# Performance work log

Hardware: AMD Instinct MI355X
Metric: run time of the kernel (lower is better)

## Reference

```python
"""Hybrid autoregressive decoder trunk: interleaved RG-LRU (Hawk/Griffin) and mLSTM (xLSTM) layers.

Each layer: macaron half-step SwiGLU FFN -> [token mixer head groups || 4-head cross-attention into memory]
from ONE combined input projection, concatenated, ONE output projection -> macaron half-step SwiGLU FFN.
Layer l uses mixer (l mod 2): 0 = RG-LRU, 1 = mLSTM. Final RMSNorm.

Inputs: x (BATCH, SEQ, D_MODEL) float32, mem (BATCH, MEM_LEN, D_MODEL) float32, per-layer parameters.
Output: (BATCH, SEQ, D_MODEL).
"""
import jax, jax.numpy as jnp
from jax import lax

D_MODEL = 1024
BATCH = 8
SEQ = 2048
DEPTH = 4

MEM_LEN = 256
N_MIXERS = 2
MIX_WIDTH = 3 * D_MODEL // 2
XA_HEADS = 4
XA_HEAD_DIM = D_MODEL // 8
XA_WIDTH = XA_HEADS * XA_HEAD_DIM
IN_WIDTH = 2 * MIX_WIDTH + XA_WIDTH
OUT_WIDTH = MIX_WIDTH + XA_WIDTH
CONV_WIDTH = 4
LRU_BLOCKS = 8
LRU_BS = MIX_WIDTH // LRU_BLOCKS
LRU_C = 8.0
ML_HEADS = 4
ML_HEAD_DIM = MIX_WIDTH // ML_HEADS
ML_QKV_BS = 4
ML_QKV_BLOCKS = MIX_WIDTH // ML_QKV_BS
ML_CHUNK = 64
D_FF = ((8 * D_MODEL // 3 + 127) // 128) * 128
N_A = (DEPTH + 1) // 2
N_B = DEPTH // 2
EPS = 1e-6


F32 = jnp.float32


def _rmsnorm(x, g):
    xf = x.astype(F32)
    y = xf * lax.rsqrt(jnp.mean(xf * xf, axis=-1, keepdims=True) + EPS)
    return (y * g.astype(F32)).astype(x.dtype)


def _swiglu(x, w_gate, w_up, w_down):
    return (jax.nn.silu(x @ w_gate) * (x @ w_up)) @ w_down


def _causal_dwconv(x, w, b):
    k_w, s = w.shape[0], x.shape[1]
    xp = jnp.pad(x, ((0, 0), (k_w - 1, 0), (0, 0)))
    y = b + xp[:, 0:s] * w[0]
    for j in range(1, k_w):
        y = y + xp[:, j:j + s] * w[j]
    return y


def _block_diag(x, w):
    b, s, _ = x.shape
    n, bi, bo = w.shape
    y = jnp.einsum('bsni,nio->bsno', x.reshape(b, s, n, bi), w)
    return y.reshape(b, s, n * bo)


def _rg_lru(x, w_r, b_r, w_i, b_i, lam):
    xf = x.astype(F32)
    r = jax.nn.sigmoid((_block_diag(x, w_r) + b_r).astype(F32))
    gi = jax.nn.sigmoid((_block_diag(x, w_i) + b_i).astype(F32))
    log_a = -LRU_C * r * jax.nn.softplus(-lam.astype(F32))
    a = jnp.exp(log_a)
    u = jnp.sqrt(-jnp.expm1(2.0 * log_a)) * (gi * xf)

    def combine(e1, e2):
        a1, b1 = e1
        a2, b2 = e2
        return a1 * a2, a2 * b1 + b2

    _, h = lax.associative_scan(combine, (a, u), axis=1)
    return h.astype(x.dtype)


def _mlstm_chunkwise(q, k, v, log_i, log_f):
    b, s, h, dh = q.shape
    nc = s // ML_CHUNK

    def to_chunks(t):
        return jnp.moveaxis(t.reshape(b, nc, ML_CHUNK, h, dh), (1, 3), (0, 2))

    def gate_chunks(t):
        return t.reshape(b, nc, ML_CHUNK, h).transpose(1, 0, 3, 2)

    causal = jnp.tril(jnp.ones((ML_CHUNK, ML_CHUNK), dtype=bool))

    def step(carry, inp):
        c_s, n_s, m = carry
        qc, kc, vc, ic, fc = inp
        bcum = jnp.cumsum(fc, axis=-1)
        dmat = bcum[..., :, None] - bcum[..., None, :] + ic[..., None, :]
        dmat = jnp.where(causal, dmat, -jnp.inf)
        inter = bcum + m[..., None]
        m_t = jnp.maximum(inter, jnp.max(dmat, axis=-1))
        w_intra = jnp.exp(dmat - m_t[..., None])
        w_inter = jnp.exp(inter - m_t)
        sc = jnp.einsum('bhtd,bhsd->bhts', qc, kc) * w_intra
        num = jnp.einsum('bhts,bhsd->bhtd', sc, vc) + w_inter[..., None] * jnp.einsum('bhvk,bhtk->bhtv', c_s, qc)
        den = jnp.sum(sc, axis=-1) + w_inter * jnp.einsum('bhk,bhtk->bht', n_s, qc)
        h_out = num / jnp.maximum(jnp.abs(den), jnp.exp(-m_t))[..., None]
        b_last = bcum[..., -1]
        g = b_last[..., None] - bcum + ic
        m_new = jnp.maximum(b_last + m, jnp.max(g, axis=-1))
        w_s = jnp.exp(g - m_new[..., None])
        decay = jnp.exp(b_last + m - m_new)
        c_new = decay[..., None, None] * c_s + jnp.einsum('bhsv,bhsk->bhvk', vc * w_s[..., None], kc)
        n_new = decay[..., None] * n_s + jnp.einsum('bhs,bhsk->bhk', w_s, kc)
        return (c_new, n_new, m_new), h_out

    init = (jnp.zeros((b, h, dh, dh), F32), jnp.zeros((b, h, dh), F32), jnp.zeros((b, h), F32))
    _, hs = lax.scan(step, init, (to_chunks(q), to_chunks(k), to_chunks(v), gate_chunks(log_i), gate_chunks(log_f)))
    return hs.transpose(1, 0, 3, 2, 4).reshape(b, s, h, dh)


def _lru_mixer(main, gate, conv_w, conv_b, w_r, b_r, w_i, b_i, lam):
    xc = _causal_dwconv(main, conv_w, conv_b)
    return _rg_lru(xc, w_r, b_r, w_i, b_i, lam) * jax.nn.gelu(gate, approximate=True)


def _mlstm_mixer(main, gate, conv_w, conv_b, w_q, w_k, w_v, w_gates, b_gates, ln_g, skip):
    b, s, _ = main.shape
    xc = jax.nn.silu(_causal_dwconv(main, conv_w, conv_b))
    q = _block_diag(xc, w_q)
    k = _block_diag(xc, w_k)
    v = _block_diag(main, w_v)
    g = (jnp.concatenate([q, k, v], axis=-1) @ w_gates + b_gates).astype(F32)
    log_i = g[..., :ML_HEADS]
    log_f = jax.nn.log_sigmoid(g[..., ML_HEADS:])

    def heads(t):
        return t.astype(F32).reshape(b, s, ML_HEADS, ML_HEAD_DIM)

    h = _mlstm_chunkwise(heads(q), heads(k) * (ML_HEAD_DIM ** -0.5), heads(v), log_i, log_f)
    mu = jnp.mean(h, axis=-1, keepdims=True)
    var = jnp.mean(jnp.square(h - mu), axis=-1, keepdims=True)
    h = ((h - mu) * lax.rsqrt(var + EPS)).reshape(b, s, MIX_WIDTH) * ln_g.astype(F32)
    h = h.astype(main.dtype)
    return (h + skip * xc) * jax.nn.silu(gate)


def _cross_attn(qx, mem_n, w_mem_kv):
    b, s, _ = qx.shape
    k_m, v_m = jnp.split(mem_n @ w_mem_kv, 2, axis=-1)
    q = qx.reshape(b, s, XA_HEADS, XA_HEAD_DIM).astype(F32)
    k_m = k_m.reshape(b, -1, XA_HEADS, XA_HEAD_DIM).astype(F32)
    v_m = v_m.reshape(b, -1, XA_HEADS, XA_HEAD_DIM).astype(F32)
    sc = jnp.einsum('bshd,bmhd->bhsm', q, k_m) * (XA_HEAD_DIM ** -0.5)
    p = jax.nn.softmax(sc, axis=-1)
    o = jnp.einsum('bhsm,bmhd->bshd', p, v_m)
    return o.reshape(b, s, XA_WIDTH).astype(qx.dtype)


def setup_inputs(seed: int = 0) -> dict:
    key = jax.random.key(seed)
    it = iter(jax.random.split(key, 40))

    def normal(shape, fan_in):
        return jax.random.normal(next(it), shape, F32) * (fan_in ** -0.5)

    def gain(shape):
        return 1.0 + 0.02 * jax.random.normal(next(it), shape, F32)

    def bias(shape, scale=0.02):
        return scale * jax.random.normal(next(it), shape, F32)

    u = jax.random.uniform(next(it), (N_A, MIX_WIDTH), F32, minval=0.9, maxval=0.999)
    a0 = u ** (1.0 / LRU_C)
    lru_lambda = jnp.log(a0) - jnp.log1p(-a0)
    b_ig = bias((N_B, ML_HEADS), 0.1)
    b_fg = jnp.linspace(3.0, 6.0, ML_HEADS, dtype=F32)[None, :] + bias((N_B, ML_HEADS), 0.01)

    return {
        'x': normal((BATCH, SEQ, D_MODEL), 1),
        'mem': normal((BATCH, MEM_LEN, D_MODEL), 1),
        'ffn1_norm': gain((DEPTH, D_MODEL)),
        'ffn1_w_gate': normal((DEPTH, D_MODEL, D_FF), D_MODEL),
        'ffn1_w_up': normal((DEPTH, D_MODEL, D_FF), D_MODEL),
        'ffn1_w_down': normal((DEPTH, D_FF, D_MODEL), D_FF),
        'mix_norm': gain((DEPTH, D_MODEL)),
        'w_in': normal((DEPTH, D_MODEL, IN_WIDTH), D_MODEL),
        'mem_norm': gain((DEPTH, D_MODEL)),
        'w_mem_kv': normal((DEPTH, D_MODEL, 2 * XA_WIDTH), D_MODEL),
        'w_out': normal((DEPTH, OUT_WIDTH, D_MODEL), OUT_WIDTH),
        'ffn2_norm': gain((DEPTH, D_MODEL)),
        'ffn2_w_gate': normal((DEPTH, D_MODEL, D_FF), D_MODEL),
        'ffn2_w_up': normal((DEPTH, D_MODEL, D_FF), D_MODEL),
        'ffn2_w_down': normal((DEPTH, D_FF, D_MODEL), D_FF),
        'lru_conv_w': normal((N_A, CONV_WIDTH, MIX_WIDTH), CONV_WIDTH),
        'lru_conv_b': bias((N_A, MIX_WIDTH)),
        'lru_w_r': normal((N_A, LRU_BLOCKS, LRU_BS, LRU_BS), LRU_BS),
        'lru_b_r': bias((N_A, MIX_WIDTH)),
        'lru_w_i': normal((N_A, LRU_BLOCKS, LRU_BS, LRU_BS), LRU_BS),
        'lru_b_i': bias((N_A, MIX_WIDTH)),
        'lru_lambda': lru_lambda,
        'ml_conv_w': normal((N_B, CONV_WIDTH, MIX_WIDTH), CONV_WIDTH),
        'ml_conv_b': bias((N_B, MIX_WIDTH)),
        'ml_w_q': normal((N_B, ML_QKV_BLOCKS, ML_QKV_BS, ML_QKV_BS), ML_QKV_BS),
        'ml_w_k': normal((N_B, ML_QKV_BLOCKS, ML_QKV_BS, ML_QKV_BS), ML_QKV_BS),
        'ml_w_v': normal((N_B, ML_QKV_BLOCKS, ML_QKV_BS, ML_QKV_BS), ML_QKV_BS),
        'ml_w_gates': normal((N_B, 3 * MIX_WIDTH, 2 * ML_HEADS), 3 * MIX_WIDTH),
        'ml_b_gates': jnp.concatenate([b_ig, b_fg], axis=-1),
        'ml_ln_g': gain((N_B, MIX_WIDTH)),
        'ml_skip': gain((N_B, MIX_WIDTH)),
        'final_norm': gain((D_MODEL,)),
    }


def reference(x, mem, ffn1_norm, ffn1_w_gate, ffn1_w_up, ffn1_w_down, mix_norm, w_in, mem_norm, w_mem_kv, w_out,
              ffn2_norm, ffn2_w_gate, ffn2_w_up, ffn2_w_down, lru_conv_w, lru_conv_b, lru_w_r, lru_b_r, lru_w_i,
              lru_b_i, lru_lambda, ml_conv_w, ml_conv_b, ml_w_q, ml_w_k, ml_w_v, ml_w_gates, ml_b_gates, ml_ln_g,
              ml_skip, final_norm):
    h = x
    for l in range(DEPTH):
        h = h + 0.5 * _swiglu(_rmsnorm(h, ffn1_norm[l]), ffn1_w_gate[l], ffn1_w_up[l], ffn1_w_down[l])
        u = _rmsnorm(h, mix_norm[l]) @ w_in[l]
        main = u[..., :MIX_WIDTH]
        gate = u[..., MIX_WIDTH:2 * MIX_WIDTH]
        qx = u[..., 2 * MIX_WIDTH:]
        j = l // N_MIXERS
        if l % N_MIXERS == 0:
            y = _lru_mixer(main, gate, lru_conv_w[j], lru_conv_b[j], lru_w_r[j], lru_b_r[j], lru_w_i[j],
                           lru_b_i[j], lru_lambda[j])
        else:
            y = _mlstm_mixer(main, gate, ml_conv_w[j], ml_conv_b[j], ml_w_q[j], ml_w_k[j], ml_w_v[j],
                             ml_w_gates[j], ml_b_gates[j], ml_ln_g[j], ml_skip[j])
        xa = _cross_attn(qx, _rmsnorm(mem, mem_norm[l]), w_mem_kv[l])
        h = h + jnp.concatenate([y, xa], axis=-1) @ w_out[l]
        h = h + 0.5 * _swiglu(_rmsnorm(h, ffn2_norm[l]), ffn2_w_gate[l], ffn2_w_up[l], ffn2_w_down[l])
    return _rmsnorm(h, final_norm)
```

## Files before the change

### kernel.hip

```cpp
#include <hip/hip_runtime.h>
#include <hip/hip_cooperative_groups.h>
#include <cstdio>
namespace cg = cooperative_groups;

#define PROBE_ML2_REP 1
#define LAS __attribute__((address_space(3)))
typedef unsigned short bf16_t;
typedef short bf16x8 __attribute__((ext_vector_type(8)));
typedef short s16x4 __attribute__((ext_vector_type(4)));
typedef float f32x4 __attribute__((ext_vector_type(4)));
typedef unsigned u32x4 __attribute__((ext_vector_type(4)));
typedef unsigned u32x2 __attribute__((ext_vector_type(2)));
typedef LAS unsigned char* lds_t;

constexpr int T_ = 16384, D_ = 1024, SEQ_ = 2048, NB_ = 8, FF_ = 2816, MIXW = 1536, INW = 3584, OUTW = 2048, MEMT = 2048;
constexpr float EPS_ = 1e-6f;
constexpr int NTHR = 512;
constexpr int LDS_BYTES = 152 * 1024;

constexpr size_t SZ_GU = (size_t)5632 * 1024 * 2, SZ_DN = (size_t)1024 * 2816 * 2, SZ_IN = (size_t)3584 * 1024 * 2, SZ_KV = (size_t)1024 * 1024 * 2, SZ_OUT = (size_t)1024 * 2048 * 2;
constexpr size_t WL_GU1 = 0, WL_D1 = WL_GU1 + SZ_GU, WL_IN = WL_D1 + SZ_DN, WL_KV = WL_IN + SZ_IN, WL_OUT = WL_KV + SZ_KV, WL_GU2 = WL_OUT + SZ_OUT, WL_D2 = WL_GU2 + SZ_GU, WL_LAYER = WL_D2 + SZ_DN;
constexpr size_t WS_WB = 0;
constexpr size_t WS_U = WS_WB + 4 * WL_LAYER;
constexpr size_t WS_XC = WS_U + (size_t)T_ * INW * 2;
constexpr size_t WS_HOUT = WS_XC + (size_t)T_ * MIXW * 2;
constexpr size_t WS_HB = WS_HOUT + (size_t)T_ * MIXW * 2;
constexpr size_t WS_MEMB = WS_HB + (size_t)T_ * D_ * 2;
constexpr size_t WS_KVM = WS_MEMB + (size_t)MEMT * D_ * 2;
constexpr size_t WS_G = WS_KVM + (size_t)MEMT * D_ * 2;
constexpr size_t WS_SS = WS_G + (size_t)T_ * 8 * 4;
constexpr size_t WS_SSM = WS_SS + (size_t)16 * T_ * 4;
constexpr size_t WS_BAR = WS_SSM + (size_t)MEMT * 16 * 4;
constexpr size_t WS_END = WS_BAR + 16384;

struct P {
    const float* in[32];
    float* out;
    unsigned char* ws;
    int ph_lo, ph_hi, coop, pad;
};
typedef const __attribute__((address_space(4))) P CP;

__device__ __forceinline__ unsigned cvt_pk_bf16(float lo, float hi) { unsigned r; asm("v_cvt_pk_bf16_f32 %0, %1, %2" : "=v"(r) : "v"(lo), "v"(hi)); return r; }
__device__ __forceinline__ float bflo(unsigned w) { return __uint_as_float(w << 16); }
__device__ __forceinline__ float bfhi(unsigned w) { return __uint_as_float(w & 0xffff0000u); }
__device__ __forceinline__ float bf2f(bf16_t b) { return __uint_as_float(((unsigned)b) << 16); }
__device__ __forceinline__ float frcp_(float x) { return __builtin_amdgcn_rcpf(x); }
__device__ __forceinline__ float sigmoidf_(float x) { return frcp_(1.0f + __expf(-x)); }
__device__ __forceinline__ float siluf_(float x) { return x * frcp_(1.0f + __expf(-x)); }
__device__ __forceinline__ float gelu_tanh_(float x) { const float u = 1.5957691216f * (x + 0.044715f * x * x * x); return x * frcp_(1.0f + __expf(-u)); }
__device__ __forceinline__ float softplusf_(float x) { return fmaxf(x, 0.f) + log1pf(__expf(-fabsf(x))); }
__device__ __forceinline__ float wave_sum(float v) {
#pragma unroll
    for (int d = 32; d >= 1; d >>= 1) v += __shfl_xor(v, d);
    return v;
}
template <class Tt> __device__ __forceinline__ Tt lds_ld(lds_t L, int off) { return *(const LAS Tt*)(L + off); }
template <class Tt> __device__ __forceinline__ void lds_st(lds_t L, int off, Tt v) { *(LAS Tt*)(L + off) = v; }
__device__ __forceinline__ bf16x8 tr_pair(lds_t L, int off0, int off1) {
    s16x4 a = __builtin_amdgcn_ds_read_tr16_b64_v4i16((LAS s16x4*)(L + off0));
    s16x4 b = __builtin_amdgcn_ds_read_tr16_b64_v4i16((LAS s16x4*)(L + off1));
    return __builtin_shufflevector(a, b, 0, 1, 2, 3, 4, 5, 6, 7);
}
__device__ __forceinline__ bf16x8 pack8(f32x4 a, f32x4 b) {
    u32x4 w; w.x = cvt_pk_bf16(a[0], a[1]); w.y = cvt_pk_bf16(a[2], a[3]); w.z = cvt_pk_bf16(b[0], b[1]); w.w = cvt_pk_bf16(b[2], b[3]);
    return __builtin_bit_cast(bf16x8, w);
}
__device__ __forceinline__ void st16_sc1(void* ptr, u32x4 v) { asm volatile("global_store_dwordx4 %0, %1, off sc1\n\ts_nop 2" :: "v"(ptr), "v"(v) : "memory"); }
#define MFMA16(a, b, c) __builtin_amdgcn_mfma_f32_16x16x32_bf16((a), (b), (c), 0, 0, 0)

#define XB_TMO      128
#define XB_XCNT(j)  (256  + 64 * (j))
#define XB_XSUB(j)  (1280 + 64 * (j))
#define XB_XGEN(j)  (2304 + 64 * (j))
#define XB_TOP      3328
#define XB_TOPGEN   3392
#define XCD_BAR_WORDS 3456
#define XB_SPIN_CAP (1u << 18)

__device__ __forceinline__ unsigned xb_ld(unsigned* p)              { return __hip_atomic_load(p, __ATOMIC_RELAXED, __HIP_MEMORY_SCOPE_AGENT); }
__device__ __forceinline__ unsigned xb_add(unsigned* p, unsigned v) { return __hip_atomic_fetch_add(p, v, __ATOMIC_RELAXED, __HIP_MEMORY_SCOPE_AGENT); }
__device__ __forceinline__ unsigned xb_xcc_id() { return (unsigned)__builtin_amdgcn_s_getreg((3 << 11) | 20) & 0xFu; }
#define XB_SPIN(cond, bar) do { unsigned _sp = 0; while (cond) { __builtin_amdgcn_s_sleep(1); \
    if ((++_sp & 255u) == 0u) { if (xb_ld(&(bar)[XB_TMO])) break; if (_sp > XB_SPIN_CAP) { atomicAdd(&(bar)[XB_TMO], 1u); break; } } } } while (0)

struct XcdBarrier {
    unsigned* bar; unsigned x;
    volatile LAS unsigned* st;
};

__device__ __forceinline__ XcdBarrier xcd_barrier_post(unsigned* bar, volatile LAS unsigned* st) {
    XcdBarrier b; b.bar = bar; b.x = xb_xcc_id(); b.st = st;
    if (threadIdx.x == 0) (void)xb_add(&bar[XB_XCNT(b.x)], 1u);
    return b;
}
__device__ __forceinline__ void xcd_barrier_complete(unsigned* bar, unsigned x, unsigned& nloc, unsigned& nx) {
    const unsigned G = gridDim.x * gridDim.y * gridDim.z;
    unsigned sum, cnt, mine, sp = 0u;
    for (;;) {
        sum = 0u; cnt = 0u; mine = 0u;
#pragma unroll
        for (unsigned j = 0; j < 16; ++j) { const unsigned c = xb_ld(&bar[XB_XCNT(j)]); sum += c; cnt += (c > 0u) ? 1u : 0u; mine = (j == x) ? c : mine; }
        if (sum == G) break;
        __builtin_amdgcn_s_sleep(1);
        if ((++sp & 255u) == 0u) { if (xb_ld(&bar[XB_TMO])) break; if (sp > XB_SPIN_CAP) { atomicAdd(&bar[XB_TMO], 1u); break; } }
    }
    nloc = mine > 0u ? mine : 1u; nx = cnt > 0u ? cnt : 1u;
}

__device__ __forceinline__ void xcd_barrier(const XcdBarrier& b) {
    asm volatile("s_waitcnt vmcnt(0)" ::: "memory");
    __syncthreads();
    if (threadIdx.x == 0) {
        unsigned* bar = b.bar;
        __builtin_amdgcn_s_waitcnt(0);
        unsigned nloc = b.st[0], nx = b.st[1];
        if (nloc == 0u) { xcd_barrier_complete(bar, b.x, nloc, nx); b.st[0] = nloc; b.st[1] = nx; }
        const unsigned old = xb_add(&bar[XB_XSUB(b.x)], 1u);
        const unsigned gen = old / nloc;
        if (old + 1u == (gen + 1u) * nloc) {
            __builtin_amdgcn_fence(__ATOMIC_RELEASE, "agent");
            asm volatile("s_waitcnt vmcnt(0)" ::: "memory");
            const unsigned og = xb_add(&bar[XB_TOP], 1u);
            const unsigned tg = og / nx;
            if (og + 1u == (tg + 1u) * nx) xb_add(&bar[XB_TOPGEN], 1u);
            else XB_SPIN(xb_ld(&bar[XB_TOPGEN]) == tg, bar);
            __builtin_amdgcn_fence(__ATOMIC_ACQUIRE, "agent");
            xb_add(&bar[XB_XGEN(b.x)], 1u);
            asm volatile("s_waitcnt vmcnt(0)" ::: "memory");
        } else {
            XB_SPIN(xb_ld(&bar[XB_XGEN(b.x)]) == gen, bar);
            __builtin_amdgcn_fence(__ATOMIC_ACQUIRE, "agent");
            asm volatile("s_waitcnt vmcnt(0)" ::: "memory");
        }
    }
    __syncthreads();
}


namespace pg8 {
constexpr int BM = 256, BK = 64, HALF = 128, HTB = HALF * BK * 2, NXCD = 8, WGM = 8;
__device__ __forceinline__ int lds_byte(int r, int c) { const int st = (r >> 4) * 2 + (c >> 5), rr = r & 15, cc = c & 31, ob = rr * 64 + cc * 2; return st * 1024 + (ob ^ (((ob >> 9) & 1) << 5)); }
__device__ __forceinline__ void stage_rc(int b, int& R, int& C) { const int st = b / 1024, sb = b % 1024, swz = sb ^ (((sb >> 9) & 1) << 5); R = (st >> 1) * 16 + swz / 64; C = (st & 1) * 32 + (swz % 64) / 2; }
__device__ __forceinline__ int perm32(int rho) { const int n = rho >> 4, i = rho & 15; return 8 * (i >> 2) + 4 * n + (i & 3); }
struct Unit { int pm, pn; };
struct Gemm { const bf16_t* A; const bf16_t* Bt; int M, N, K, lda; };
struct StaticOrder {
    int nM, nN, nwg, G, c;
    __device__ void init(int M, int N, int G_, int c_) { nM = M / BM; nN = N / BM; nwg = nM * nN; G = G_; c = c_; }
    __device__ bool next(int i, Unit& u) const {
        const long L = (long)i * G + c; if (L >= nwg) return false;
        int wgid = (int)L; { const int q = nwg / NXCD, r = nwg % NXCD, xcd = wgid % NXCD, off = wgid / NXCD; wgid = (xcd < r ? xcd * (q + 1) : r * (q + 1) + (xcd - r) * q) + off; }
        const int nig = WGM * nN, gid = wgid / nig, fm = gid * WGM, gsz = (nM - fm) < WGM ? (nM - fm) : WGM;
        u.pm = fm + ((wgid % nig) % gsz); u.pn = (wgid % nig) / gsz; return true;
    }
};

template <class Epi>
__device__ __forceinline__ void gemm_phase(lds_t lds, const Gemm g, const StaticOrder& S, const Epi& E) {
    int tid_ = threadIdx.x; asm volatile("" : "+v"(tid_)); const int tid = tid_, wid = __builtin_amdgcn_readfirstlane(tid >> 6), lane = tid & 63, wr = wid >> 2, wc = wid & 3, fr = lane & 15, fq = lane >> 4;
    const int K = g.K, nt = K / BK, lda = g.lda;
    unsigned voffA[2], voffB[2];
#pragma unroll
    for (int i = 0; i < 2; ++i) { int R, C; stage_rc(tid * 16 + i * 8192, R, C); const int Rb = Epi::PERM ? ((R & ~31) + perm32(R & 31)) : R;
        voffA[i] = (unsigned)(R * lda + C) * 2u; voffB[i] = (unsigned)(Rb * K + C) * 2u; }
    const size_t kstep = (size_t)(BK * 2);
    const size_t hstepA = (size_t)HALF * lda * 2, hstepB = (size_t)HALF * K * 2;
    const size_t tstepA = 2 * hstepA, tstepB = 2 * hstepB;
    const unsigned ldsw = (unsigned)wid * 1024u;
    const int aoff = lds_byte(wr * 64 + fr, fq * 8), boff = lds_byte(wc * 32 + fr, fq * 8);
#define PG8_SA(b, h) (((b) * 2 + (h)) * HTB)
#define PG8_SB(b, h) ((4 + (b) * 2 + (h)) * HTB)
#define PG8_STAGE(bufoff, gbase, voff) do { _Pragma("unroll") for (int _i = 0; _i < 2; ++_i) \
        __builtin_amdgcn_global_load_lds((const unsigned*)((const char*)(gbase) + (voff)[_i]), (LAS unsigned*)(lds + (bufoff) + ldsw + _i * 8192), 16, 0, 0); } while (0)
#define PG8_LDA(dst, b, h) do { _Pragma("unroll") for (int m = 0; m < 4; ++m) _Pragma("unroll") for (int k = 0; k < 2; ++k) dst[m][k] = *(const LAS bf16x8*)(lds + PG8_SA(b, h) + aoff + m * 2048 + k * 1024); } while (0)
#define PG8_LDB(dst, b, h) do { _Pragma("unroll") for (int n = 0; n < 2; ++n) _Pragma("unroll") for (int k = 0; k < 2; ++k) dst[n][k] = *(const LAS bf16x8*)(lds + PG8_SB(b, h) + boff + n * 2048 + k * 1024); } while (0)
#define PG8_MMA(ai, bj, At, Bt) do { __builtin_amdgcn_s_setprio(1); _Pragma("unroll") for (int m = 0; m < 4; ++m) _Pragma("unroll") for (int n = 0; n < 2; ++n) _Pragma("unroll") for (int k = 0; k < 2; ++k) \
        acc[ai][bj][m][n] = __builtin_amdgcn_mfma_f32_16x16x32_bf16(Bt[n][k], At[m][k], acc[ai][bj][m][n], 0, 0, 0); __builtin_amdgcn_s_setprio(0); } while (0)
#define PG8_WAIT_V(n) asm volatile("s_waitcnt vmcnt(" #n ")" ::: "memory")
#define PG8_WAIT_L(n) asm volatile("s_waitcnt lgkmcnt(" #n ")" ::: "memory")
#define PG8_BAR __builtin_amdgcn_s_barrier()
#define PG8_SCHED __builtin_amdgcn_sched_barrier(0)
    Unit cur, nxt; int ui = 0;
    if (!S.next(0, cur)) return;
    f32x4 acc[2][2][4][2];
    E.init(acc, cur, wr, wc, fr, fq);
    bf16x8 At[4][2], B0[2][2], B1[2][2];
    E.rowscales(lds, tid * 32, cur.pm, wr, fr, fq);
    const char* cA = (const char*)g.A + (size_t)cur.pm * tstepA; const char* cB = (const char*)g.Bt + (size_t)cur.pn * tstepB;
    PG8_STAGE(PG8_SB(0, 0), cB, voffB); PG8_STAGE(PG8_SA(0, 0), cA, voffA); PG8_STAGE(PG8_SB(0, 1), cB + hstepB, voffB); PG8_STAGE(PG8_SA(0, 1), cA + hstepA, voffA);
    if (wr == 1) PG8_BAR;
    PG8_WAIT_V(4); PG8_BAR;
    PG8_STAGE(PG8_SB(1, 0), cB + kstep, voffB); PG8_STAGE(PG8_SA(1, 0), cA + kstep, voffA); PG8_STAGE(PG8_SB(1, 1), cB + hstepB + kstep, voffB);
    PG8_WAIT_V(6); PG8_BAR;
    for (;;) {
        const bool has_next = S.next(ui + 1, nxt);
        const char* nA = has_next ? (const char*)g.A + (size_t)nxt.pm * tstepA : cA; const char* nB = has_next ? (const char*)g.Bt + (size_t)nxt.pn * tstepB : cB;
        for (int t = 0; t < nt; t += 2) {
            const bool last = (t == nt - 2);
            const char* a1 = cA + (size_t)(t + 1) * kstep;
            const char* a2 = last ? nA : cA + (size_t)(t + 2) * kstep; const char* b2 = last ? nB : cB + (size_t)(t + 2) * kstep;
            const char* a3 = a2 + kstep; const char* b3 = b2 + kstep;
            PG8_LDB(B0, 0, 0); PG8_SCHED; PG8_LDA(At, 0, 0); PG8_STAGE(PG8_SA(1, 1), a1 + hstepA, voffA);
            PG8_WAIT_L(8); PG8_BAR; PG8_WAIT_L(0); PG8_MMA(0, 0, At, B0); PG8_BAR; PG8_SCHED;
            PG8_LDB(B1, 0, 1); PG8_STAGE(PG8_SB(0, 0), b2, voffB);
            PG8_BAR; PG8_WAIT_L(0); PG8_MMA(0, 1, At, B1); PG8_BAR;
            PG8_LDA(At, 0, 1); PG8_STAGE(PG8_SA(0, 0), a2, voffA);
            PG8_BAR; PG8_WAIT_L(0); PG8_MMA(1, 0, At, B0); PG8_BAR; PG8_SCHED;
            PG8_STAGE(PG8_SB(0, 1), b2 + hstepB, voffB);
            PG8_WAIT_V(6); PG8_BAR; PG8_MMA(1, 1, At, B1); PG8_BAR;
            PG8_LDB(B0, 1, 0); PG8_SCHED; PG8_LDA(At, 1, 0); PG8_STAGE(PG8_SA(0, 1), a2 + hstepA, voffA);
            PG8_WAIT_L(8); PG8_BAR; PG8_WAIT_L(0); PG8_MMA(0, 0, At, B0); PG8_BAR; PG8_SCHED;
            PG8_LDB(B1, 1, 1); PG8_STAGE(PG8_SB(1, 0), b3, voffB);
            PG8_BAR; PG8_WAIT_L(0); PG8_MMA(0, 1, At, B1); PG8_BAR;
            PG8_LDA(At, 1, 1); PG8_STAGE(PG8_SA(1, 0), a3, voffA);
            PG8_BAR; PG8_WAIT_L(0); PG8_MMA(1, 0, At, B0); PG8_BAR; PG8_SCHED;
            PG8_STAGE(PG8_SB(1, 1), b3 + hstepB, voffB);
            PG8_WAIT_V(6); PG8_BAR; PG8_MMA(1, 1, At, B1); PG8_BAR;
        }
        E(acc, lds, tid * 32, cur, wr, wc, fr, fq);
        if (!has_next) break;
        E.init(acc, nxt, wr, wc, fr, fq);
        if (nxt.pm != cur.pm) E.rowscales(lds, tid * 32, nxt.pm, wr, fr, fq);
        cur = nxt; cA = nA; cB = nB; ++ui;
    }
    PG8_WAIT_V(0);
    if (wr == 0) PG8_BAR;
    PG8_BAR;
#undef PG8_SA
#undef PG8_SB
#undef PG8_STAGE
#undef PG8_LDA
#undef PG8_LDB
#undef PG8_MMA
#undef PG8_WAIT_V
#undef PG8_WAIT_L
#undef PG8_BAR
#undef PG8_SCHED
}

__device__ __forceinline__ float rowscale(const float* ss, int row) {
    const f32x4 a = *(const f32x4*)(ss + (size_t)row * 16), b = *(const f32x4*)(ss + (size_t)row * 16 + 4), c = *(const f32x4*)(ss + (size_t)row * 16 + 8), d = *(const f32x4*)(ss + (size_t)row * 16 + 12);
    const float s = ((a[0] + a[1]) + (a[2] + a[3])) + ((b[0] + b[1]) + (b[2] + b[3])) + ((c[0] + c[1]) + (c[2] + c[3])) + ((d[0] + d[1]) + (d[2] + d[3]));
    return rsqrtf(s * (1.0f / 1024.0f) + EPS_); }

struct EpiAll {
    static constexpr bool PERM = true;
    int mode; bf16_t* O; int ldc; const float* ss; float* H; float* ssn;
    __device__ __forceinline__ void init(f32x4 (&acc)[2][2][4][2], const Unit& u, int wr, int wc, int fr, int fq) const {
        if (mode == 2) {
            const int row0 = u.pm * BM + wr * 64 + fr, col0 = u.pn * BM + wc * 32 + 8 * fq;
#pragma unroll
            for (int ai = 0; ai < 2; ++ai)
#pragma unroll
                for (int m = 0; m < 4; ++m)
#pragma unroll
                    for (int bj = 0; bj < 2; ++bj) { const u32x4 hw = *(const u32x4*)(O + (size_t)(row0 + ai * HALF + m * 16) * D_ + col0 + bj * HALF);
                        acc[ai][bj][m][0] = (f32x4){bflo(hw.x), bfhi(hw.x), bflo(hw.y), bfhi(hw.y)}; acc[ai][bj][m][1] = (f32x4){bflo(hw.z), bfhi(hw.z), bflo(hw.w), bfhi(hw.w)}; }
        } else {
#pragma unroll
            for (int a = 0; a < 2; ++a)
#pragma unroll
                for (int b = 0; b < 2; ++b)
#pragma unroll
                    for (int m = 0; m < 4; ++m)
#pragma unroll
                        for (int n = 0; n < 2; ++n) acc[a][b][m][n] = (f32x4){0.f, 0.f, 0.f, 0.f};
        }
    }
    __device__ __forceinline__ void rowscales(lds_t lds, int tslot, int pm, int wr, int fr, int fq) const {
        float rs[2][4];
        if (mode != 2) { const int row0 = pm * BM + wr * 64 + fr; f32x4 t[2][4];
#pragma unroll
            for (int ai = 0; ai < 2; ++ai)
#pragma unroll
                for (int m = 0; m < 4; ++m) t[ai][m] = *(const f32x4*)(ss + (size_t)(row0 + ai * HALF + m * 16) * 16 + 4 * fq);
#pragma unroll
            for (int ai = 0; ai < 2; ++ai)
#pragma unroll
                for (int m = 0; m < 4; ++m) { float sm = (t[ai][m][0] + t[ai][m][1]) + (t[ai][m][2] + t[ai][m][3]);
                    sm += __shfl_xor(sm, 16); sm += __shfl_xor(sm, 32);
                    rs[ai][m] = rsqrtf(sm * (1.0f / 1024.0f) + EPS_); }
            *(LAS f32x4*)(lds + 131072 + tslot) = (f32x4){rs[0][0], rs[0][1], rs[0][2], rs[0][3]};
            *(LAS f32x4*)(lds + 131072 + tslot + 16) = (f32x4){rs[1][0], rs[1][1], rs[1][2], rs[1][3]}; }
    }
    __device__ __forceinline__ void operator()(const f32x4 (&acc)[2][2][4][2], lds_t lds, int tslot, const Unit& u, int wr, int wc, int fr, int fq) const {
        const int row0 = u.pm * BM + wr * 64 + fr;
        if (mode != 2) {
            float rs[2][4];
            { const f32x4 r0 = *(const LAS f32x4*)(lds + 131072 + tslot), r1 = *(const LAS f32x4*)(lds + 131072 + tslot + 16);
              rs[0][0] = r0[0]; rs[0][1] = r0[1]; rs[0][2] = r0[2]; rs[0][3] = r0[3]; rs[1][0] = r1[0]; rs[1][1] = r1[1]; rs[1][2] = r1[2]; rs[1][3] = r1[3]; }
            if (mode == 0) {
                const int col0 = u.pn * 128 + wc * 32 + 8 * fq;
#pragma unroll
                for (int ai = 0; ai < 2; ++ai)
#pragma unroll
                    for (int m = 0; m < 4; ++m) { const int row = row0 + ai * HALF + m * 16; const float r1 = rs[ai][m];
                        float v[8];
#pragma unroll
                        for (int n = 0; n < 2; ++n)
#pragma unroll
                            for (int j = 0; j < 4; ++j) { const float gt = acc[ai][0][m][n][j] * r1, up = acc[ai][1][m][n][j] * r1; v[n * 4 + j] = siluf_(gt) * up; }
                        u32x4 w; w.x = cvt_pk_bf16(v[0], v[1]); w.y = cvt_pk_bf16(v[2], v[3]); w.z = cvt_pk_bf16(v[4], v[5]); w.w = cvt_pk_bf16(v[6], v[7]);
                        st16_sc1(O + (size_t)row * FF_ + col0, w); }
            } else {
                const int col0 = u.pn * BM + wc * 32 + 8 * fq;
#pragma unroll
// ... 389 lines not shown
        }
        f32x4 ao[4];
#pragma unroll
        for (int i = 0; i < 4; ++i) ao[i] = (f32x4){0.f, 0.f, 0.f, 0.f};
#pragma unroll
        for (int i = 0; i < 6; ++i) { const bf16x8 af = pack8(CT[2 * i], CT[2 * i + 1]);
#pragma unroll
            for (int t2 = 0; t2 < 4; ++t2) { const int qo = QIo + (16 * t2 + fr) * 784 + (192 * kh + 32 * i + 4 * fq) * 2;
                const s16x4 lo = lds_ld<s16x4>(L, qo), hi = lds_ld<s16x4>(L, qo + 32);
                ao[t2] = MFMA16(af, __builtin_shufflevector(lo, hi, 0, 1, 2, 3, 4, 5, 6, 7), ao[t2]); }
            __builtin_amdgcn_sched_barrier(0); }
#pragma unroll
        for (int t2 = 0; t2 < 4; ++t2) { const float wi = lds_ld<float>(L, WIo + (16 * t2 + fr) * 4); ao[t2] = ao[t2] * wi; }
        {
            const int t = tid >> 3, part = tid & 7; float s = 0.f;
#pragma unroll
            for (int i = 0; i < 6; ++i) { const u32x4 raw = lds_ld<u32x4>(L, QIo + t * 784 + part * 96 + i * 16);
                const f32x4 n0 = lds_ld<f32x4>(L, NSo + (part * 48 + i * 8) * 4), n1 = lds_ld<f32x4>(L, NSo + (part * 48 + i * 8 + 4) * 4);
                s += bflo(raw.x) * n0[0] + bfhi(raw.x) * n0[1] + bflo(raw.y) * n0[2] + bfhi(raw.y) * n0[3] + bflo(raw.z) * n1[0] + bfhi(raw.z) * n1[1] + bflo(raw.w) * n1[2] + bfhi(raw.w) * n1[3]; }
            s += __shfl_xor(s, 1); s += __shfl_xor(s, 2); s += __shfl_xor(s, 4);
            if (part == 0) lds_st<float>(L, NQo + t * 4, s);
        }
        __syncthreads();
        if (c + 1 < 32) {
            if (tid < 384) {
#pragma unroll
                for (int it = 0; it < 4; ++it) pre[it] = *(const u32x4*)(XC + (size_t)(r0 + 64 + rg * 8 + it) * MIXW + hh * 384 + 8 * cg);
            }
            if (wid == 0) { pli = G[(size_t)(r0 + 64 + lane) * 8 + hh]; plf = G[(size_t)(r0 + 64 + lane) * 8 + 4 + hh]; }
        }
        {
            const int o0 = VIo + (32 * kh + 8 * fq + (fr >> 2)) * 144 + (16 * vt + 4 * (fr & 3)) * 2;
            const bf16x8 av = tr_pair(L, o0, o0 + 4 * 144);
#pragma unroll
            for (int t2 = 0; t2 < 4; ++t2) ao[t2] = MFMA16(av, lds_ld<bf16x8>(L, PTo + (16 * t2 + fr) * 144 + (32 * kh + 8 * fq) * 2), ao[t2]);
        }
        if (kh == 1) {
#pragma unroll
            for (int t2 = 0; t2 < 4; ++t2)
#pragma unroll
                for (int rg = 0; rg < 4; ++rg) lds_st<float>(L, OXo + ((vt * 16 + 4 * fq + rg) * 64 + 16 * t2 + fr) * 4, ao[t2][rg]);
        }
        {
            bf16x8 bv[2];
#pragma unroll
            for (int ks = 0; ks < 2; ++ks) { const int o0 = VIo + (32 * ks + 8 * fq + (fr >> 2)) * 144 + (16 * vt + 4 * (fr & 3)) * 2;
                const bf16x8 raw = tr_pair(L, o0, o0 + 4 * 144); const u32x4 rw = __builtin_bit_cast(u32x4, raw);
                const f32x4 w0 = lds_ld<f32x4>(L, WSo + (32 * ks + 8 * fq) * 4), w1 = lds_ld<f32x4>(L, WSo + (32 * ks + 8 * fq + 4) * 4);
                u32x4 o; o.x = cvt_pk_bf16(bflo(rw.x) * w0[0], bfhi(rw.x) * w0[1]); o.y = cvt_pk_bf16(bflo(rw.y) * w0[2], bfhi(rw.y) * w0[3]);
                o.z = cvt_pk_bf16(bflo(rw.z) * w1[0], bfhi(rw.z) * w1[1]); o.w = cvt_pk_bf16(bflo(rw.w) * w1[2], bfhi(rw.w) * w1[3]);
                bv[ks] = __builtin_bit_cast(bf16x8, o); }
#pragma unroll
            for (int kt = 0; kt < 12; ++kt) { f32x4 a = CT[kt] * decay;
#pragma unroll
                for (int ks = 0; ks < 2; ++ks) { const int o0 = KIo + (32 * ks + 8 * fq + (fr >> 2)) * 784 + (192 * kh + 16 * kt + 4 * (fr & 3)) * 2;
                    a = MFMA16(tr_pair(L, o0, o0 + 4 * 784), bv[ks], a); }
                CT[kt] = a; if ((kt & 1) == 1) __builtin_amdgcn_sched_barrier(0); }
        }
        if (tid < 192) { float n0 = decay * lds_ld<float>(L, NSo + tid * 8), n1 = decay * lds_ld<float>(L, NSo + tid * 8 + 4);
#pragma unroll 4
            for (int s4 = 0; s4 < 16; ++s4) { const f32x4 w4 = lds_ld<f32x4>(L, WSo + s4 * 16);
#pragma unroll
                for (int j = 0; j < 4; ++j) { const unsigned kk = lds_ld<unsigned>(L, KIo + (4 * s4 + j) * 784 + tid * 4); n0 += w4[j] * bflo(kk); n1 += w4[j] * bfhi(kk); } }
            lds_st<float>(L, NSo + tid * 8, n0); lds_st<float>(L, NSo + tid * 8 + 4, n1); }
        __syncthreads();
        if (kh == 0) {
#pragma unroll
            for (int t2 = 0; t2 < 4; ++t2) { const int t = 16 * t2 + fr;
                const float dn = fmaxf(fabsf(lds_ld<float>(L, DNo + t * 4) + lds_ld<float>(L, WIo + t * 4) * lds_ld<float>(L, NQo + t * 4)), lds_ld<float>(L, EMo + t * 4));
                const float inv = frcp_(dn); float hv[4];
#pragma unroll
                for (int rg = 0; rg < 4; ++rg) hv[rg] = (ao[t2][rg] + lds_ld<float>(L, OXo + ((vt * 16 + 4 * fq + rg) * 64 + t) * 4)) * inv;
                u32x2 w; w.x = cvt_pk_bf16(hv[0], hv[1]); w.y = cvt_pk_bf16(hv[2], hv[3]);
                *(u32x2*)(HO + (size_t)(r0 + t) * MIXW + hh * 384 + vb * 64 + 16 * vt + 4 * fq) = w; }
        }
        m_cur = m_new;
    }
}

__device__ __forceinline__ void phase_ml3(CP& p, int jl) {
    int tid_ = threadIdx.x; asm volatile("" : "+v"(tid_)); const int tid = tid_, lane = tid & 63, wid = tid >> 6;
    bf16_t* U = (bf16_t*)(p.ws + WS_U); const bf16_t* XC = (const bf16_t*)(p.ws + WS_XC); const bf16_t* HO = (const bf16_t*)(p.ws + WS_HOUT);
    const int gw = blockIdx.x * 8 + wid, nw = gridDim.x * 8, hh = gw & 3;
    float lg[6], sk[6];
#pragma unroll
    for (int i = 0; i < 3; ++i) { const int c = jl * MIXW + hh * 384 + 128 * i + 2 * lane; lg[2 * i] = p.in[29][c]; lg[2 * i + 1] = p.in[29][c + 1]; sk[2 * i] = p.in[30][c]; sk[2 * i + 1] = p.in[30][c + 1]; }
    for (int rb = (gw >> 2) * 4; rb < T_; rb += (nw >> 2) * 4) {
        unsigned hr[4][3], xr[4][3], gr[4][3];
#pragma unroll
        for (int r = 0; r < 4; ++r)
#pragma unroll
            for (int i = 0; i < 3; ++i) { const int c = hh * 384 + 128 * i + 2 * lane; const size_t row = (size_t)(rb + r);
                hr[r][i] = *(const unsigned*)(HO + row * MIXW + c); xr[r][i] = *(const unsigned*)(XC + row * MIXW + c); gr[r][i] = *(const unsigned*)(U + row * INW + MIXW + c); }
#pragma unroll
        for (int r = 0; r < 4; ++r) { float h[6]; float s = 0.f;
#pragma unroll
            for (int i = 0; i < 3; ++i) { h[2 * i] = bflo(hr[r][i]); h[2 * i + 1] = bfhi(hr[r][i]); s += h[2 * i] + h[2 * i + 1]; }
            const float mu = wave_sum(s) * (1.0f / 384.0f); float v2 = 0.f;
#pragma unroll
            for (int i = 0; i < 6; ++i) { h[i] -= mu; v2 += h[i] * h[i]; }
            const float rstd = rsqrtf(wave_sum(v2) * (1.0f / 384.0f) + EPS_);
#pragma unroll
            for (int i = 0; i < 3; ++i) { const int c = hh * 384 + 128 * i + 2 * lane;
                const float y0 = (h[2 * i] * rstd * lg[2 * i] + sk[2 * i] * bflo(xr[r][i])) * siluf_(bflo(gr[r][i]));
                const float y1 = (h[2 * i + 1] * rstd * lg[2 * i + 1] + sk[2 * i + 1] * bfhi(xr[r][i])) * siluf_(bfhi(gr[r][i]));
                *(unsigned*)(U + (size_t)(rb + r) * INW + MIXW + c) = cvt_pk_bf16(y0, y1); } }
    }
}

__device__ __forceinline__ void phase_final(CP& p) {
    int tid_ = threadIdx.x; asm volatile("" : "+v"(tid_)); const int tid = tid_, lane = tid & 63, wid = tid >> 6; float* out = p.out; const float* g = p.in[31]; const bf16_t* HB = (const bf16_t*)(p.ws + WS_HB);
    for (int row = blockIdx.x * 8 + wid; row < T_; row += gridDim.x * 8) { float v[16]; float s2 = 0.f;
#pragma unroll
        for (int i = 0; i < 2; ++i) { const u32x4 hw = *(const u32x4*)(HB + (size_t)row * D_ + i * 512 + lane * 8);
            v[8 * i + 0] = bflo(hw.x); v[8 * i + 1] = bfhi(hw.x); v[8 * i + 2] = bflo(hw.y); v[8 * i + 3] = bfhi(hw.y); v[8 * i + 4] = bflo(hw.z); v[8 * i + 5] = bfhi(hw.z); v[8 * i + 6] = bflo(hw.w); v[8 * i + 7] = bfhi(hw.w); }
#pragma unroll
        for (int i = 0; i < 16; ++i) s2 += v[i] * v[i];
        const float rs = rsqrtf(wave_sum(s2) * (1.0f / 1024.0f) + EPS_);
#pragma unroll
        for (int i = 0; i < 2; ++i) { const int c = i * 512 + lane * 8; const f32x4 g0 = *(const f32x4*)(g + c), g1 = *(const f32x4*)(g + c + 4);
            *(f32x4*)(out + (size_t)row * D_ + c) = (f32x4){v[8 * i] * rs * g0[0], v[8 * i + 1] * rs * g0[1], v[8 * i + 2] * rs * g0[2], v[8 * i + 3] * rs * g0[3]};
            *(f32x4*)(out + (size_t)row * D_ + c + 4) = (f32x4){v[8 * i + 4] * rs * g1[0], v[8 * i + 5] * rs * g1[1], v[8 * i + 6] * rs * g1[2], v[8 * i + 7] * rs * g1[3]}; } }
}

constexpr int MK_PRO = 1, MK_GEMM = 2, MK_LRU = 4, MK_XA = 8, MK_ML1 = 16, MK_ML2 = 32, MK_ML3 = 64, MK_FIN = 128, MK_ALL = 255;
template <int MASK>
__global__ void __launch_bounds__(NTHR, 2) mega(P p_arg) {
    extern __shared__ __attribute__((aligned(16))) unsigned char shm[];
    lds_t L = (lds_t)shm;
    cg::grid_group grid = cg::this_grid();
    CP* kp0 = (CP*)__builtin_amdgcn_kernarg_segment_ptr();
    const int G = (int)gridDim.x, bid = (int)blockIdx.x;
    const int ph_lo = p_arg.ph_lo, ph_hi = p_arg.ph_hi, coop = p_arg.coop, sub = p_arg.pad;
    __builtin_amdgcn_fence(__ATOMIC_ACQUIRE, "agent");
    if (threadIdx.x < 4) *(volatile LAS unsigned*)(L + LDS_BYTES - 16 + 4 * threadIdx.x) = 0u;
    __syncthreads();
    XcdBarrier xbar = xcd_barrier_post((unsigned*)(p_arg.ws + WS_BAR), (volatile LAS unsigned*)(L + LDS_BYTES - 16));
    for (int ph = ph_lo; ph < ph_hi; ++ph) {
        CP* kp = kp0; asm volatile("" : "+s"(kp)); CP& p = *kp; unsigned char* ws = p.ws;
        int type, l = 0;
        if (ph == 0) type = 0; else if (ph == 33) type = 11;
        else { const int q = ph - 1, pr = q >> 4, r = q & 15;
            if (r < 7) { l = 2 * pr; type = r < 3 ? r + 1 : (r == 3 ? 4 : r + 4); }
            else { l = 2 * pr + 1; const int r2 = r - 7; type = r2 < 3 ? r2 + 1 : r2 + 2; } }
        const unsigned char* wb = ws + WS_WB + (size_t)l * WL_LAYER; const int jl = l >> 1;
        float* SS = (float*)(ws + WS_SS); bf16_t* HB = (bf16_t*)(ws + WS_HB); bf16_t* U = (bf16_t*)(ws + WS_U);
#ifdef PROBE_REP_TYPES
        const int nrep = ((PROBE_REP_TYPES >> type) & 1) ? 2 : 1;
#else
        const int nrep = 1;
#endif
        for (int rep = 0; rep < nrep; ++rep) {
        if (type == 0) { if constexpr ((MASK & MK_PRO) != 0) phase_prologue(p, L); }
        else if (type == 1 || type == 9 || type == 2 || type == 8 || type == 10 || type == 3) {
            if constexpr ((MASK & MK_GEMM) != 0) {
            const int npass = type == 3 ? 2 : 1;
            for (int pass = 0; pass < npass; ++pass) {
                pg8::Gemm g; pg8::EpiAll E; int c = bid;
                g.M = T_; g.N = 1024; g.K = 1024; g.lda = 1024; g.A = HB; E.O = U; E.ldc = INW; E.H = p.out; E.ssn = SS; E.ss = SS;
                if (type == 1 || type == 9) { g.Bt = (const bf16_t*)(wb + (type == 1 ? WL_GU1 : WL_GU2)); g.N = 5632; E.mode = 0; E.ss = SS; }
                else if (type == 3) { E.mode = 1;
                    if (pass == 0) { g.A = (const bf16_t*)(ws + WS_MEMB); g.Bt = (const bf16_t*)(wb + WL_KV); g.M = MEMT; E.O = (bf16_t*)(ws + WS_KVM); E.ldc = 1024; E.ss = (const float*)(ws + WS_SSM); }
                    else { g.Bt = (const bf16_t*)(wb + WL_IN); g.N = INW; E.ss = SS; c = (bid + (G / 16) * 8) % G; } }
                else { E.mode = 2; E.O = HB; E.ssn = SS;
                    if (type == 8) { g.A = U + MIXW; g.Bt = (const bf16_t*)(wb + WL_OUT); g.K = OUTW; g.lda = INW; }
                    else { g.A = U; g.Bt = (const bf16_t*)(wb + (type == 2 ? WL_D1 : WL_D2)); g.K = FF_; g.lda = FF_; } }
                pg8::StaticOrder S; S.init(g.M, g.N, G, c); pg8::gemm_phase(L, g, S, E);
            }
            if constexpr ((MASK & MK_PRO) != 0) {
                if (l == 0 && G == 256) {
                    if (type == 1 && bid >= 128) transpose_range(p, L, 5888 + (bid - 128), 5888 + 2200, 128);
                    else if (type == 3 && bid >= 32 && bid < 128) transpose_range(p, L, 5888 + 2200 + (bid - 32), 5888 + 3688, 96);
                    else if (type == 9 && bid >= 128) transpose_range(p, L, 5888 + 3688 + (bid - 128), 2 * 5888, 128);
                } else if (l == 0 && type == 9) transpose_range(p, L, 5888 + bid, 2 * 5888, G);
            } }
        } else if (type == 4) {
            if constexpr ((MASK & MK_LRU) != 0) { if (sub != 2) for (int it = bid; it < 256; it += G) lru_item(p, jl, it, L); }
            if constexpr ((MASK & MK_XA) != 0) { if (sub != 1) { for (int it = bid; it < 512; it += G) xattn_item(p, it, L);
#ifdef DBG_THRASH
                { const u32x4* src = (const u32x4*)(ws + WS_WB) + (size_t)bid * 131072; unsigned acc = 0;
                  for (int i = threadIdx.x; i < 131072; i += NTHR) { const u32x4 v = src[i]; acc ^= v.x ^ v.y ^ v.z ^ v.w; }
                  if (acc == 0x12345u) ((unsigned*)(ws + WS_G))[0] = acc; }
#endif
            } }
        } else if (type == 5) { if constexpr ((MASK & MK_ML1) != 0) for (int it = bid; it < 256; it += G) ml1_item(p, jl, it, L); }
        else if (type == 6) {
            if (sub == 0 && G > 192) {
                if (bid < 192) { if constexpr ((MASK & MK_ML2) != 0) for (int r2_ = 0; r2_ < PROBE_ML2_REP; ++r2_) ml2_item(p, jl, bid, L); }
                else { if constexpr ((MASK & MK_XA) != 0) for (int it = bid - 192; it < 512; it += G - 192) xattn_item(p, it, L);
                       if constexpr ((MASK & MK_PRO) != 0) { if (l == 1) transpose_range(p, L, 2 * 5888 + bid - 192, 4 * 5888, G - 192); } }
            } else {
                if constexpr ((MASK & MK_ML2) != 0) { if (sub != 2) for (int it = bid; it < 192; it += G) ml2_item(p, jl, it, L); }
                if constexpr ((MASK & MK_XA) != 0) { if (sub != 1) for (int it = bid; it < 512; it += G) xattn_item(p, it, L); }
                if constexpr ((MASK & MK_PRO) != 0) { if (l == 1 && sub != 1) transpose_range(p, L, 2 * 5888 + bid, 4 * 5888, G); }
            }
        } else if (type == 7) { if constexpr ((MASK & MK_ML3) != 0) phase_ml3(p, jl); }
        else { if constexpr ((MASK & MK_FIN) != 0) phase_final(p); }
        }
#ifdef PROBE_XSYNC
        if (coop) for (int xs = 0; xs < PROBE_XSYNC; ++xs) grid.sync();
#endif
        if (coop && ph + 1 < ph_hi) {
            if (coop == 2) grid.sync();
            else xcd_barrier(xbar);
        }
    }
    __builtin_amdgcn_fence(__ATOMIC_RELEASE, "agent");
}
constexpr int NPH = 1 + 4 * 7 + 2 * 2 + 1;

#define DBG_NOXA 0
#define DBG_NOLRU 0
#define DBG_SKIP 0x0
#ifndef MK_LAUNCHES
#define MK_LAUNCHES 1
#endif

template <int MASK> static bool prep(int& per_cu) {
    if (hipFuncSetAttribute((const void*)mega<MASK>, hipFuncAttributeMaxDynamicSharedMemorySize, LDS_BYTES) != hipSuccess) { fprintf(stderr, "kernel_launch: hipFuncSetAttribute failed (mask %d)\n", MASK); return false; }
    if (hipOccupancyMaxActiveBlocksPerMultiprocessor(&per_cu, (const void*)mega<MASK>, NTHR, LDS_BYTES) != hipSuccess || per_cu < 1) { fprintf(stderr, "kernel_launch: occupancy query says %d (mask %d)\n", per_cu, MASK); per_cu = 1; }
    (void)hipGetLastError();
    return true;
}
template <int MASK> static void launch1(const P& p, int grid, hipStream_t stream) { hipLaunchKernelGGL(mega<MASK>, dim3(grid), dim3(NTHR), LDS_BYTES, stream, p); }

extern "C" void kernel_launch(void* const* d_in, const int* in_sizes, int n_in, void* d_out, int out_size, void* d_ws, size_t ws_size, hipStream_t stream) {
    static int grid = 0;
    if (grid == 0) {
        if (n_in != 32 || out_size != T_ * D_ || ws_size < WS_END) { fprintf(stderr, "kernel_launch: unexpected shapes (n_in %d out %d ws %zu need %zu)\n", n_in, out_size, ws_size, (size_t)WS_END); grid = -1; return; }
        int dev = 0, cus = 0, per_cu = 0;
        (void)hipGetDevice(&dev); (void)hipDeviceGetAttribute(&cus, hipDeviceAttributeMultiprocessorCount, dev);
        bool ok = true;
#if MK_LAUNCHES == 1
        ok = prep<MK_ALL>(per_cu);
#else
        ok = prep<MK_PRO>(per_cu) && prep<MK_GEMM>(per_cu) && prep<MK_LRU>(per_cu) && prep<MK_XA>(per_cu) && prep<MK_ML1>(per_cu) && prep<MK_ML2>(per_cu) && prep<MK_ML3>(per_cu) && prep<MK_FIN>(per_cu);
#endif
        if (!ok) { grid = -1; return; }
        grid = cus > 0 ? cus : 256;
    }
    if (grid < 0) return;
    P p{};
    for (int i = 0; i < 32; ++i) p.in[i] = (const float*)d_in[i];
    p.out = (float*)d_out; p.ws = (unsigned char*)d_ws;
#if MK_LAUNCHES == 1
    p.ph_lo = 0; p.ph_hi = NPH; p.coop = 1; p.pad = 0;
    (void)hipMemsetAsync((unsigned char*)d_ws + WS_BAR, 0, XCD_BAR_WORDS * 4, stream);
    void* args[] = {&p};
    hipError_t e = hipLaunchCooperativeKernel((const void*)mega<MK_ALL>, dim3(grid), dim3(NTHR), args, LDS_BYTES, stream);
    if (e != hipSuccess) fprintf(stderr, "cooperative launch failed: %s (grid %d)\n", hipGetErrorString(e), grid);
#else
    for (int i = 0; i < NPH; ++i) { p.ph_lo = i; p.ph_hi = i + 1; p.coop = 0; p.pad = 0;
        int type;
        if (i == 0) type = 0; else if (i == 33) type = 11; else { const int q = i - 1, r = q & 15; if (r < 7) type = r < 3 ? r + 1 : (r == 3 ? 4 : r + 4); else { const int r2 = r - 7; type = r2 < 3 ? r2 + 1 : r2 + 2; } }
        if (type == 0) launch1<MK_PRO>(p, grid, stream);
#ifdef DBG_SKIP
        else if (((DBG_SKIP >> type) & 1) != 0) {}
#endif
        else if (type == 4) { p.pad = 1; if (!DBG_NOLRU) launch1<MK_LRU>(p, grid, stream); p.pad = 2; if (!DBG_NOXA) launch1<MK_XA>(p, grid, stream); }
        else if (type == 5) launch1<MK_ML1>(p, grid, stream);
        else if (type == 6) { p.pad = 1; launch1<MK_ML2>(p, grid, stream); p.pad = 2; launch1<MK_XA>(p, grid, stream); }
        else if (type == 7) launch1<MK_ML3>(p, grid, stream);
        else if (type == 11) launch1<MK_FIN>(p, grid, stream);
        else launch1<MK_GEMM>(p, grid, stream);
    }
#endif
}
```

Baseline: 4.569 ms.

## Split last layer's input projection to overlap part with mLSTM phase

For layer 3 in cooperative mode with 256 blocks, the memory KV projection moves into the FFN gate/up phase (run by blocks 128+), and the input projection is split. Phase 3 computes only column tiles outside a skipped range of the input GEMM. The remaining 1536 columns are computed by 64 idle blocks during the mLSTM phase (type 6, bid>=192). The goal is to shorten the critical path by filling idle CUs in the mLSTM/cross-attention phase. The risk is that column-tile skipping or data dependencies (mLSTM needing those columns) are wrong, and that the extra work contends with mLSTM for resources.

```diff
diff --git a/kernel.hip b/kernel.hip
--- a/kernel.hip
+++ b/kernel.hip
@@ -146,13 +146,13 @@
 struct Unit { int pm, pn; };
 struct Gemm { const bf16_t* A; const bf16_t* Bt; int M, N, K, lda; };
 struct StaticOrder {
-    int nM, nN, nwg, G, c;
-    __device__ void init(int M, int N, int G_, int c_) { nM = M / BM; nN = N / BM; nwg = nM * nN; G = G_; c = c_; }
+    int nM, nN, nwg, G, c, sf, sl;
+    __device__ void init(int M, int N, int G_, int c_) { nM = M / BM; nN = N / BM; nwg = nM * nN; G = G_; c = c_; sf = 1 << 30; sl = 0; }
     __device__ bool next(int i, Unit& u) const {
         const long L = (long)i * G + c; if (L >= nwg) return false;
         int wgid = (int)L; { const int q = nwg / NXCD, r = nwg % NXCD, xcd = wgid % NXCD, off = wgid / NXCD; wgid = (xcd < r ? xcd * (q + 1) : r * (q + 1) + (xcd - r) * q) + off; }
         const int nig = WGM * nN, gid = wgid / nig, fm = gid * WGM, gsz = (nM - fm) < WGM ? (nM - fm) : WGM;
-        u.pm = fm + ((wgid % nig) % gsz); u.pn = (wgid % nig) / gsz; return true;
+        u.pm = fm + ((wgid % nig) % gsz); u.pn = (wgid % nig) / gsz; if (u.pn >= sf) u.pn += sl; return true;
     }
 };
 
@@ -848,20 +848,27 @@
 #endif
         for (int rep = 0; rep < nrep; ++rep) {
         if (type == 0) { if constexpr ((MASK & MK_PRO) != 0) phase_prologue(p, L); }
-        else if (type == 1 || type == 9 || type == 2 || type == 8 || type == 10 || type == 3) {
+        else {
+        const bool split = (l == 3) && coop && G == 256;
+        const bool gemm_now = (type == 1 || type == 9 || type == 2 || type == 8 || type == 10 || type == 3) || (type == 6 && split && bid >= 192);
+        if (gemm_now) {
             if constexpr ((MASK & MK_GEMM) != 0) {
-            const int npass = type == 3 ? 2 : 1;
+            const int npass = ((type == 3 && !split) || (type == 1 && split)) ? 2 : 1;
             for (int pass = 0; pass < npass; ++pass) {
-                pg8::Gemm g; pg8::EpiAll E; int c = bid;
+                pg8::Gemm g; pg8::EpiAll E; int c = bid, Ge = G, sf = 1 << 30, sl = 0;
                 g.M = T_; g.N = 1024; g.K = 1024; g.lda = 1024; g.A = HB; E.O = U; E.ldc = INW; E.H = p.out; E.ssn = SS; E.ss = SS;
-                if (type == 1 || type == 9) { g.Bt = (const bf16_t*)(wb + (type == 1 ? WL_GU1 : WL_GU2)); g.N = 5632; E.mode = 0; E.ss = SS; }
-                else if (type == 3) { E.mode = 1;
-                    if (pass == 0) { g.A = (const bf16_t*)(ws + WS_MEMB); g.Bt = (const bf16_t*)(wb + WL_KV); g.M = MEMT; E.O = (bf16_t*)(ws + WS_KVM); E.ldc = 1024; E.ss = (const float*)(ws + WS_SSM); }
-                    else { g.Bt = (const bf16_t*)(wb + WL_IN); g.N = INW; E.ss = SS; c = (bid + (G / 16) * 8) % G; } }
+                const bool kvpass = (type == 3 && !split && pass == 0) || (type == 1 && split && pass == 1);
+                if (kvpass) { E.mode = 1; g.A = (const bf16_t*)(ws + WS_MEMB); g.Bt = (const bf16_t*)(wb + WL_KV); g.M = MEMT; E.O = (bf16_t*)(ws + WS_KVM); E.ldc = 1024; E.ss = (const float*)(ws + WS_SSM);
+                    if (type == 1) c = bid >= 128 ? bid - 128 : (1 << 20); }
+                else if (type == 1 || type == 9) { g.Bt = (const bf16_t*)(wb + (type == 1 ? WL_GU1 : WL_GU2)); g.N = 5632; E.mode = 0; }
+                else if (type == 3) { E.mode = 1; g.Bt = (const bf16_t*)(wb + WL_IN);
+                    if (split) { g.N = 2048; sf = 6; sl = 6; }
+                    else { g.N = INW; c = (bid + (G / 16) * 8) % G; } }
+                else if (type == 6) { E.mode = 1; g.Bt = (const bf16_t*)(wb + WL_IN); g.N = 1536; sf = 0; sl = 6; Ge = 64; c = bid - 192; }
                 else { E.mode = 2; E.O = HB; E.ssn = SS;
                     if (type == 8) { g.A = U + MIXW; g.Bt = (const bf16_t*)(wb + WL_OUT); g.K = OUTW; g.lda = INW; }
                     else { g.A = U; g.Bt = (const bf16_t*)(wb + (type == 2 ? WL_D1 : WL_D2)); g.K = FF_; g.lda = FF_; } }
-                pg8::StaticOrder S; S.init(g.M, g.N, G, c); pg8::gemm_phase(L, g, S, E);
+                pg8::StaticOrder S; S.init(g.M, g.N, Ge, c); S.sf = sf; S.sl = sl; pg8::gemm_phase(L, g, S, E);
             }
             if constexpr ((MASK & MK_PRO) != 0) {
                 if (l == 0 && G == 256) {
@@ -870,7 +877,9 @@
                     else if (type == 9 && bid >= 128) transpose_range(p, L, 5888 + 3688 + (bid - 128), 2 * 5888, 128);
                 } else if (l == 0 && type == 9) transpose_range(p, L, 5888 + bid, 2 * 5888, G);
             } }
-        } else if (type == 4) {
+        }
+        if (type == 4) {
+
             if constexpr ((MASK & MK_LRU) != 0) { if (sub != 2) for (int it = bid; it < 256; it += G) lru_item(p, jl, it, L); }
             if constexpr ((MASK & MK_XA) != 0) { if (sub != 1) { for (int it = bid; it < 512; it += G) xattn_item(p, it, L);
 #ifdef DBG_THRASH
@@ -891,7 +900,8 @@
                 if constexpr ((MASK & MK_PRO) != 0) { if (l == 1 && sub != 1) transpose_range(p, L, 2 * 5888 + bid, 4 * 5888, G); }
             }
         } else if (type == 7) { if constexpr ((MASK & MK_ML3) != 0) phase_ml3(p, jl); }
-        else { if constexpr ((MASK & MK_FIN) != 0) phase_final(p); }
+        else if (type == 11) { if constexpr ((MASK & MK_FIN) != 0) phase_final(p); }
+        }
         }
 #ifdef PROBE_XSYNC
         if (coop) for (int xs = 0; xs < PROBE_XSYNC; ++xs) grid.sync();
```

Measured after the change: 4.553 ms. About the same (-0.3%).
